# Kernel optimization log

Measured on AMD Instinct MI355X. Metric: run time of the kernel, lower is better.

Reference implementation:

```python
"""Two-layer hybrid bidirectional encoder trunk with sandwich RMSNorm.

Even layers: one combined input projection feeds two parallel head groups,
  A = differential attention with ALiBi and B = multi-head latent attention
  with a decoupled rotary key. Each group is multiplied by its own SiLU gate
  path, the two are concatenated and sent through one output projection.
Odd layers: one combined input projection feeds C = 2-D neighbourhood
  attention with a learned 2-D relative-position bias and D = grouped-query
  attention with RMS-normalised q/k and 2-D axial rotary positions, gated,
  concatenated, output-projected.
Every layer: x <- x + RMSNorm_post(mixer(RMSNorm_pre(x))).

Input  x: (BATCH, SEQ, D_MODEL) float32.  Output: (BATCH, SEQ, D_MODEL).
"""
import math
import jax, jax.numpy as jnp
from jax import lax
import numpy as np

D_MODEL = 2048
BATCH = 4
SEQ = 4096
DEPTH = 2

GRID_W = 64
Q_BLOCK = 128
NORM_EPS = 1e-6
ROPE_THETA = 10000.0
NEG_INF = -1e30

A_HEADS = 8
A_DQK = 64
A_DV = 2 * A_DQK
A_WIDTH = A_HEADS * A_DV
B_HEADS = 8
B_NOPE = 128
B_ROPE = 64
B_DV = 128
B_Q_RANK = 768
B_KV_RANK = 512
B_WIDTH = B_HEADS * B_DV
C_HEADS = 8
C_DH = 128
C_WIDTH = C_HEADS * C_DH
NA_KH = 8
NA_KW = 16
D_HEADS = 8
D_KV_HEADS = 2
D_DH = 128
D_WIDTH = D_HEADS * D_DH

EVEN_SPLITS = (A_HEADS * 2 * A_DQK, A_HEADS * 2 * A_DQK, A_WIDTH, A_WIDTH,
               B_Q_RANK, B_KV_RANK, B_ROPE, B_WIDTH)
ODD_SPLITS = (C_WIDTH, C_WIDTH, C_WIDTH, C_WIDTH,
              D_HEADS * D_DH, D_KV_HEADS * D_DH, D_KV_HEADS * D_DH, D_WIDTH)
EVEN_IN = sum(EVEN_SPLITS)
ODD_IN = sum(ODD_SPLITS)
N_EVEN = (DEPTH + 1) // 2
N_ODD = DEPTH // 2


def rms_norm(x, gain):
    xf = x.astype(jnp.float32)
    y = xf * lax.rsqrt(jnp.mean(xf * xf, axis=-1, keepdims=True) + NORM_EPS)
    return (y * gain.astype(jnp.float32)).astype(x.dtype)


def split_cols(h, sizes):
    idx = np.cumsum(sizes)[:-1].tolist()
    return jnp.split(h, idx, axis=-1)


def rope(x, pos):
    half = x.shape[-1] // 2
    inv = ROPE_THETA ** (-jnp.arange(half, dtype=jnp.float32) / half)
    ang = pos.astype(jnp.float32)[:, None] * inv[None, :]
    shape = (1, x.shape[1]) + (1,) * (x.ndim - 3) + (half,)
    cos, sin = jnp.cos(ang).reshape(shape), jnp.sin(ang).reshape(shape)
    xf = x.astype(jnp.float32)
    x1, x2 = xf[..., :half], xf[..., half:]
    return jnp.concatenate([x1 * cos - x2 * sin, x1 * sin + x2 * cos], axis=-1).astype(x.dtype)


def axial_rope(x, row, col):
    half = x.shape[-1] // 2
    return jnp.concatenate([rope(x[..., :half], row), rope(x[..., half:], col)], axis=-1)


def to_blocks(t):
    b, s = t.shape[:2]
    return jnp.moveaxis(t.reshape((b, s // Q_BLOCK, Q_BLOCK) + t.shape[2:]), 1, 0)


def from_blocks(t):
    t = jnp.moveaxis(t, 0, 1)
    return t.reshape((t.shape[0], t.shape[1] * t.shape[2]) + t.shape[3:])


def diff_attention(q, k, v, lam, subln, lambda_init):
    b, s = q.shape[:2]
    q = q.reshape(b, s, A_HEADS, 2, A_DQK)
    k = k.reshape(b, s, A_HEADS, 2, A_DQK)
    v = v.reshape(b, s, A_HEADS, A_DV)
    pos = jnp.arange(s, dtype=jnp.float32)
    slopes = 2.0 ** (-8.0 * jnp.arange(1, A_HEADS + 1, dtype=jnp.float32) / A_HEADS)
    scale = A_DQK ** -0.5

    def block(args):
        qb, pb = args
        sc = jnp.einsum('bqhmd,bkhmd->bhmqk', qb, k).astype(jnp.float32) * scale
        alibi = -slopes[:, None, None] * jnp.abs(pb[:, None] - pos[None, :])[None]
        p = jax.nn.softmax(sc + alibi[None, :, None], axis=-1)
        w = p[:, :, 0] - lam * p[:, :, 1]
        return jnp.einsum('bhqk,bkhd->bqhd', w.astype(v.dtype), v)

    o = from_blocks(lax.map(block, (to_blocks(q), pos.reshape(-1, Q_BLOCK))))
    o = rms_norm(o, subln) * (1.0 - lambda_init)
    return o.reshape(b, s, A_WIDTH)


def latent_attention(cq, ckv, k_rope, q_norm, w_uq, kv_norm, w_ukv):
    b, s = cq.shape[:2]
    pos = jnp.arange(s)
    q = (rms_norm(cq, q_norm) @ w_uq).reshape(b, s, B_HEADS, B_NOPE + B_ROPE)
    q_nope, q_pe = q[..., :B_NOPE], rope(q[..., B_NOPE:], pos)
    kv = (rms_norm(ckv, kv_norm) @ w_ukv).reshape(b, s, B_HEADS, B_NOPE + B_DV)
    k_nope, v = kv[..., :B_NOPE], kv[..., B_NOPE:]
    k_pe = rope(k_rope, pos)
    scale = (B_NOPE + B_ROPE) ** -0.5

    def block(args):
        qn, qp = args
        sc = (jnp.einsum('bqhd,bkhd->bhqk', qn, k_nope)
              + jnp.einsum('bqhr,bkr->bhqk', qp, k_pe))
        p = jax.nn.softmax(sc.astype(jnp.float32) * scale, axis=-1)
        return jnp.einsum('bhqk,bkhd->bqhd', p.astype(v.dtype), v)

    o = from_blocks(lax.map(block, (to_blocks(q_nope), to_blocks(q_pe))))
    return o.reshape(b, s, B_WIDTH)


def neighbourhood_attention(q, k, v, rpb):
    b, s = q.shape[:2]
    rows = s // GRID_W
    kh = min(NA_KH, rows)
    scale = C_DH ** -0.5
    qg = q.reshape(b, rows, GRID_W, C_HEADS, C_DH)
    kg = k.reshape(b, rows, GRID_W, C_HEADS, C_DH)
    vg = v.reshape(b, rows, GRID_W, C_HEADS, C_DH)
    r = jnp.arange(rows)
    r0 = jnp.clip(r - kh // 2, 0, rows - kh)
    row_idx = r0[:, None] + jnp.arange(kh)[None, :]
    kb = kg[:, row_idx]
    vb = vg[:, row_idx]
    c = jnp.arange(GRID_W)
    c0 = jnp.clip(c - NA_KW // 2, 0, GRID_W - NA_KW)
    col_in = (c[None, :] >= c0[:, None]) & (c[None, :] < c0[:, None] + NA_KW)
    dr = row_idx - r[:, None] + NA_KH - 1
    dc = jnp.clip(c[None, :] - c[:, None], -(NA_KW - 1), NA_KW - 1) + NA_KW - 1
    bias = rpb[:, dr[:, None, :, None], dc[None, :, None, :]]
    sc = jnp.einsum('brqhd,brkwhd->bhrqkw', qg, kb).astype(jnp.float32) * scale + bias[None]
    sc = jnp.where(col_in[:, None, :], sc, NEG_INF)
    p = jax.nn.softmax(sc, axis=(-2, -1))
    o = jnp.einsum('bhrqkw,brkwhd->brqhd', p.astype(vb.dtype), vb)
    return o.reshape(b, s, C_WIDTH)


def axial_gqa(q, k, v, q_norm, k_norm):
    b, s = q.shape[:2]
    t = jnp.arange(s)
    row, col = t // GRID_W, t % GRID_W
    q = axial_rope(rms_norm(q.reshape(b, s, D_HEADS, D_DH), q_norm), row, col)
    k = axial_rope(rms_norm(k.reshape(b, s, D_KV_HEADS, D_DH), k_norm), row, col)
    q = q.reshape(b, s, D_KV_HEADS, D_HEADS // D_KV_HEADS, D_DH)
    v = v.reshape(b, s, D_KV_HEADS, D_DH)
    scale = D_DH ** -0.5

    def block(qb):
        sc = jnp.einsum('bqhgd,bkhd->bhgqk', qb, k).astype(jnp.float32) * scale
        p = jax.nn.softmax(sc, axis=-1)
        return jnp.einsum('bhgqk,bkhd->bqhgd', p.astype(v.dtype), v)

    o = from_blocks(lax.map(block, to_blocks(q)))
    return o.reshape(b, s, D_WIDTH)


def even_mixer(h, w_in, w_out, lq1, lk1, lq2, lk2, subln, q_norm, w_uq, kv_norm, w_ukv, lambda_init):
    qa, ka, va, ga, cq, ckv, kr, gb = split_cols(h @ w_in, EVEN_SPLITS)
    lam = (jnp.exp(jnp.sum(lq1.astype(jnp.float32) * lk1.astype(jnp.float32)))
           - jnp.exp(jnp.sum(lq2.astype(jnp.float32) * lk2.astype(jnp.float32))) + lambda_init)
    oa = diff_attention(qa, ka, va, lam, subln, lambda_init) * jax.nn.silu(ga)
    ob = latent_attention(cq, ckv, kr, q_norm, w_uq, kv_norm, w_ukv) * jax.nn.silu(gb)
    return jnp.concatenate([oa, ob], axis=-1) @ w_out


def odd_mixer(h, w_in, w_out, rpb, q_norm, k_norm):
    qc, kc, vc, gc, qd, kd, vd, gd = split_cols(h @ w_in, ODD_SPLITS)
    oc = neighbourhood_attention(qc, kc, vc, rpb) * jax.nn.silu(gc)
    od = axial_gqa(qd, kd, vd, q_norm, k_norm) * jax.nn.silu(gd)
    return jnp.concatenate([oc, od], axis=-1) @ w_out


def setup_inputs(seed: int = 0) -> dict:
    key = jax.random.key(seed)
    ks = jax.random.split(key, 20)

    def nrm(k, shape, scale):
        return jax.random.normal(k, shape, jnp.float32) * scale

    def gain(k, shape):
        return 1.0 + 0.02 * jax.random.normal(k, shape, jnp.float32)

    return {
        "x": nrm(ks[0], (BATCH, SEQ, D_MODEL), 1.0),
        "pre_norm": gain(ks[1], (DEPTH, D_MODEL)),
        "post_norm": gain(ks[2], (DEPTH, D_MODEL)),
        "even_w_in": nrm(ks[3], (N_EVEN, D_MODEL, EVEN_IN), D_MODEL ** -0.5),
        "even_w_out": nrm(ks[4], (N_EVEN, A_WIDTH + B_WIDTH, D_MODEL), (A_WIDTH + B_WIDTH) ** -0.5),
        "diff_lambda_q1": nrm(ks[5], (N_EVEN, A_DQK), 0.1),
        "diff_lambda_k1": nrm(ks[6], (N_EVEN, A_DQK), 0.1),
        "diff_lambda_q2": nrm(ks[7], (N_EVEN, A_DQK), 0.1),
        "diff_lambda_k2": nrm(ks[8], (N_EVEN, A_DQK), 0.1),
        "diff_subln": gain(ks[9], (N_EVEN, A_DV)),
        "mla_q_norm": gain(ks[10], (N_EVEN, B_Q_RANK)),
        "mla_w_uq": nrm(ks[11], (N_EVEN, B_Q_RANK, B_HEADS * (B_NOPE + B_ROPE)), B_Q_RANK ** -0.5),
        "mla_kv_norm": gain(ks[12], (N_EVEN, B_KV_RANK)),
        "mla_w_ukv": nrm(ks[13], (N_EVEN, B_KV_RANK, B_HEADS * (B_NOPE + B_DV)), B_KV_RANK ** -0.5),
        "odd_w_in": nrm(ks[14], (N_ODD, D_MODEL, ODD_IN), D_MODEL ** -0.5),
        "odd_w_out": nrm(ks[15], (N_ODD, C_WIDTH + D_WIDTH, D_MODEL), (C_WIDTH + D_WIDTH) ** -0.5),
        "na_rpb": nrm(ks[16], (N_ODD, C_HEADS, 2 * NA_KH - 1, 2 * NA_KW - 1), 0.1),
        "gqa_q_norm": gain(ks[17], (N_ODD, D_DH)),
        "gqa_k_norm": gain(ks[18], (N_ODD, D_DH)),
    }


def reference(x, pre_norm, post_norm, even_w_in, even_w_out, diff_lambda_q1, diff_lambda_k1,
              diff_lambda_q2, diff_lambda_k2, diff_subln, mla_q_norm, mla_w_uq, mla_kv_norm,
              mla_w_ukv, odd_w_in, odd_w_out, na_rpb, gqa_q_norm, gqa_k_norm):
    for layer in range(DEPTH):
        i = layer // 2
        h = rms_norm(x, pre_norm[layer])
        if layer % 2 == 0:
            lambda_init = 0.8 - 0.6 * math.exp(-0.3 * layer)
            m = even_mixer(h, even_w_in[i], even_w_out[i], diff_lambda_q1[i], diff_lambda_k1[i],
                           diff_lambda_q2[i], diff_lambda_k2[i], diff_subln[i], mla_q_norm[i],
                           mla_w_uq[i], mla_kv_norm[i], mla_w_ukv[i], lambda_init)
        else:
            m = odd_mixer(h, odd_w_in[i], odd_w_out[i], na_rpb[i], gqa_q_norm[i], gqa_k_norm[i])
        x = x + rms_norm(m, post_norm[layer])
    return x
```

## Files before the change

kernel.hip:

```cpp
#include <hip/hip_runtime.h>
#include <hip/hip_bf16.h>
#include <cstdio>
#include <cstdint>
#include <cmath>
__device__ __forceinline__ int fresh_tid() { int t = threadIdx.x; asm volatile("" : "+v"(t)); return t; }
namespace pg8 {
#define PG8_LAS __attribute__((address_space(3)))
typedef unsigned short bf16_t;
typedef short bf16x8 __attribute__((ext_vector_type(8)));
typedef float f32x4 __attribute__((ext_vector_type(4)));
typedef unsigned u32x4 __attribute__((ext_vector_type(4)));
constexpr int BM = 256, BK = 64, HALF = 128, HTB = HALF * BK * 2  , STAGE_BYTES = 8 * HTB, NXCD = 8, WGM = 8;

__host__ __device__ __forceinline__ int lds_byte(int r, int c) { const int st = (r >> 4) * 2 + (c >> 5), rr = r & 15, cc = c & 31, ob = rr * 64 + cc * 2; return st * 1024 + (ob ^ (((ob >> 9) & 1) << 5)); }
__host__ __device__ __forceinline__ void stage_rc(int b, int& R, int& C) { const int st = b / 1024, sb = b % 1024, swz = sb ^ (((sb >> 9) & 1) << 5); R = (st >> 1) * 16 + swz / 64; C = (st & 1) * 32 + (swz % 64) / 2; }
__host__ __device__ __forceinline__ int perm32(int rho) { const int n = rho >> 4, i = rho & 15; return 8 * (i >> 2) + 4 * n + (i & 3); }

struct Unit { int pm, pn; };
struct Gemm { const bf16_t* A; const bf16_t* Bt; int M, N, K, lda; };

struct StaticOrder {
    int nM, nN, nwg, G, c;
    __host__ __device__ void init(int M, int N, int G_, int c_) { nM = M / BM; nN = N / BM; nwg = nM * nN; G = G_; c = c_; }
    __host__ __device__ bool next(int i, Unit& u) const {
// ... 183 lines not shown
    if constexpr (!ALIGN_EPI) { if (wr == 0) PG8_BAR; }
    PG8_BAR;
    if constexpr (Epi::AFTER_DRAIN) { E.fused(acc, cur, wr, wc, fr, fq, lds, wid, lane); S.done(cur); }
#undef PG8_SA
#undef PG8_SB
#undef PG8_STAGE
#undef PG8_LDA
#undef PG8_LDB
#undef PG8_MMA
#undef PG8_WAIT_V
#undef PG8_WAIT_L
#undef PG8_BAR
#undef PG8_SCHED
}
}
#ifndef GEMM_SP2
#define GEMM_SP2 true
#endif
#ifndef GEMM_ALIGN
#define GEMM_ALIGN true
#endif
#ifndef SINGLE_LAUNCH
#define SINGLE_LAUNCH 1
#endif
constexpr int NB = 4, SEQ = 4096, DM = 2048, MTOK = NB * SEQ;
constexpr int NIN = 6656;
constexpr float EPS = 1e-6f, LOG2E = 1.4426950408889634f;
constexpr int E_QA = 0, E_KA = 1024, E_VA = 2048, E_GA = 3072, E_CQ = 4096, E_CKV = 4864, E_GB = 5376, E_KR = 6400;
constexpr int O_QC = 0, O_KC = 1024, O_VC = 2048, O_GC = 3072, O_QD = 4096, O_KD = 5120, O_VD = 5376, O_GD = 5632;
constexpr int QMW = 1536, KVW = 2048;
constexpr int SSLD = 20;

constexpr size_t MiB = 1u << 20;
constexpr size_t WS_CTL = 0, CTL_ZERO_BYTES = 1 * MiB;
constexpr size_t WS_TAB = 1 * MiB;
constexpr size_t WS_RSS = 2 * MiB;
constexpr size_t WS_SSQ = 4 * MiB;
constexpr size_t WS_CONST = 6 * MiB;
constexpr size_t WS_WIN0 = 8 * MiB, WS_WOUT0 = 34 * MiB, WS_WUQ = 42 * MiB, WS_WUKV = 45 * MiB, WS_WIN1 = 47 * MiB, WS_WOUT1 = 73 * MiB;
constexpr size_t WS_XN = 96 * MiB;
constexpr size_t WS_KVM = WS_XN;
constexpr size_t WS_H1 = 160 * MiB;
constexpr size_t WS_MB = WS_H1;
constexpr size_t WS_QM = 368 * MiB;
constexpr size_t WS_X1B = 368 * MiB;
constexpr size_t WS_ATT = 432 * MiB;
constexpr size_t WS_KPE = 496 * MiB;
constexpr size_t WS_KG = 498 * MiB;
constexpr size_t WS_END = 506 * MiB;
constexpr int CW_BAR = 4096, CW_KMAX = 8192, CW_QCTR = 12288;

constexpr int RING_OFF = 0, RING_BYTES = 131072;
constexpr int LDSCTL_OFF = RING_BYTES, MISC_OFF = LDSCTL_OFF + 320;
constexpr int LDS_BYTES = 147456;
constexpr int NWAVES = 8;

#define GAS __attribute__((address_space(1)))
#define LAS __attribute__((address_space(3)))
typedef unsigned short bf16;
typedef unsigned v4u __attribute__((ext_vector_type(4)));
typedef unsigned v2u __attribute__((ext_vector_type(2)));
typedef float f32x4 __attribute__((ext_vector_type(4)));
typedef float f32x2 __attribute__((ext_vector_type(2)));
typedef GAS unsigned gu32;
#define RLX_AGENT __ATOMIC_RELAXED, __HIP_MEMORY_SCOPE_AGENT
#define LDS_WAIT() asm volatile("s_waitcnt lgkmcnt(0)" ::: "memory")
#define VM_WAIT() asm volatile("s_waitcnt vmcnt(0)" ::: "memory")
// ... 59 lines not shown
    if (threadIdx.x == 0) {
        unsigned* bar = b.bar;
        __builtin_amdgcn_s_waitcnt(0);
        unsigned nloc = b.st[0], nx = b.st[1];
        if (nloc == 0u) { xcd_barrier_complete(bar, b.x, nloc, nx); b.st[0] = nloc; b.st[1] = nx; }
        const unsigned old = xb_add(&bar[XB_XSUB(b.x)], 1u);
        const unsigned gen = old / nloc;
        if (old + 1u == (gen + 1u) * nloc) {
            __builtin_amdgcn_fence(__ATOMIC_RELEASE, "agent");
            asm volatile("s_waitcnt vmcnt(0)" ::: "memory");
            const unsigned og = xb_add(&bar[XB_TOP], 1u);
            const unsigned tg = og / nx;
            if (og + 1u == (tg + 1u) * nx) xb_add(&bar[XB_TOPGEN], 1u);
            else XB_SPIN(xb_ld(&bar[XB_TOPGEN]) == tg, bar);
            __builtin_amdgcn_fence(__ATOMIC_ACQUIRE, "agent");
            xb_add(&bar[XB_XGEN(b.x)], 1u);
            asm volatile("s_waitcnt vmcnt(0)" ::: "memory");
        } else {
            XB_SPIN(xb_ld(&bar[XB_XGEN(b.x)]) == gen, bar);
            __builtin_amdgcn_fence(__ATOMIC_ACQUIRE, "agent");
            asm volatile("s_waitcnt vmcnt(0)" ::: "memory");
        }
    }
    __syncthreads();
}


#ifndef FA_PVP
#define FA_PVP 0
#endif
#ifndef FA_SETPRIO
#define FA_SETPRIO 0
#endif
namespace fa {
typedef short bf16x8 __attribute__((ext_vector_type(8)));
typedef short s16x4 __attribute__((ext_vector_type(4)));
typedef float f32x16 __attribute__((ext_vector_type(16)));
typedef unsigned u32x4 __attribute__((ext_vector_type(4)));
constexpr int R_V = 0, R_K1 = 49152, R_K2 = 98304;
constexpr int L_WS = 122880, L_RPB = 124928, L_QMAX = 127488, L_END = 127552;
constexpr int SHM_V = 16384, SHM_K1 = 16384, SHM_K2 = 8192;
constexpr float THR2 = 8.f;
#define FA_SBAR() __builtin_amdgcn_sched_barrier(0)
#define FA_KSWZ(row, colB) ((row) * 256 + ((colB) ^ (((row) & 15) << 4)))
#define FA_K2SWZ(row, ch) ((row) * 128 + ((((ch) ^ ((row) >> 1)) & 7) << 4))
__device__ __forceinline__ int crow(int r, int hi) { return (r & 3) + 8 * (r >> 2) + 4 * hi; }
template <int X> __device__ __forceinline__ float swz_xor(float v) { return __int_as_float(__builtin_amdgcn_ds_swizzle(__float_as_int(v), (X << 10) | 0x1f)); }
__device__ __forceinline__ unsigned cvtpk(float lo, float hi) { unsigned r; asm volatile("v_cvt_pk_bf16_f32 %0, %1, %2" : "=v"(r) : "v"(lo), "v"(hi)); return r; }
__device__ __forceinline__ bf16x8 pack8(const float* f) { u32x4 w = {cvtpk(f[0], f[1]), cvtpk(f[2], f[3]), cvtpk(f[4], f[5]), cvtpk(f[6], f[7])}; return __builtin_bit_cast(bf16x8, w); }
__device__ __forceinline__ void unpack8(bf16x8 v, float* f) { const u32x4 w = __builtin_bit_cast(u32x4, v);
    f[0] = __uint_as_float(w.x << 16); f[1] = __uint_as_float(w.x & 0xffff0000u); f[2] = __uint_as_float(w.y << 16); f[3] = __uint_as_float(w.y & 0xffff0000u);
    f[4] = __uint_as_float(w.z << 16); f[5] = __uint_as_float(w.z & 0xffff0000u); f[6] = __uint_as_float(w.w << 16); f[7] = __uint_as_float(w.w & 0xffff0000u); }

__device__ __forceinline__ void partialSM(f32x16& p0, f32x16& p1, float& m_reg, float& alpha) {
    float pmax = p0[0];
#pragma unroll
    for (int r = 1; r < 16; ++r) pmax = fmaxf(pmax, p0[r]);
#pragma unroll
    for (int r = 0; r < 16; ++r) pmax = fmaxf(pmax, p1[r]);
    { auto rr = __builtin_amdgcn_permlane32_swap(__float_as_uint(pmax), __float_as_uint(pmax), false, false); pmax = fmaxf(__uint_as_float(rr[0]), __uint_as_float(rr[1])); }
    const bool keep = __all(pmax - m_reg <= THR2); const float mx = fmaxf(m_reg, pmax), mn = keep ? m_reg : mx;
    alpha = keep ? 1.f : __builtin_amdgcn_exp2f(m_reg - mx); m_reg = mn;
#pragma unroll
    for (int r = 0; r < 16; ++r) { p0[r] -= mn; p1[r] -= mn; }
#pragma unroll
    for (int r = 0; r < 16; ++r) p0[r] = __builtin_amdgcn_exp2f(p0[r]);
}
__device__ __forceinline__ void finishSM(f32x16& p0, f32x16& p1, float alpha, float& l_reg, bf16x8& pa0, bf16x8& pa1, bf16x8& pa2, bf16x8& pa3) {
#pragma unroll
    for (int r = 0; r < 16; ++r) p1[r] = __builtin_amdgcn_exp2f(p1[r]);
    float ps = 0;
#pragma unroll
    for (int r = 0; r < 16; ++r) ps += p0[r];
#pragma unroll
    for (int r = 0; r < 16; ++r) ps += p1[r];
    { auto rr = __builtin_amdgcn_permlane32_swap(__float_as_uint(ps), __float_as_uint(ps), false, false); ps = __uint_as_float(rr[0]) + __uint_as_float(rr[1]); }
    l_reg = l_reg * alpha + ps;
#define FA_PK4(P, BASE, OUT) do { unsigned a0 = cvtpk(P[BASE + 0], P[BASE + 1]), a1 = cvtpk(P[BASE + 2], P[BASE + 3]);   \
    unsigned b0 = cvtpk(P[BASE + 4], P[BASE + 5]), b1 = cvtpk(P[BASE + 6], P[BASE + 7]);                              \
    auto r0 = __builtin_amdgcn_permlane32_swap(a0, b0, false, false); auto r1 = __builtin_amdgcn_permlane32_swap(a1, b1, false, false); \
    u32x4 w = {r0[0], r1[0], r0[1], r1[1]}; OUT = __builtin_bit_cast(bf16x8, w); } while (0)
    FA_PK4(p0, 0, pa0); FA_PK4(p0, 8, pa1); FA_PK4(p1, 0, pa2); FA_PK4(p1, 8, pa3);
#undef FA_PK4
}
template <int D1, int D2>
__device__ __forceinline__ void qkt(f32x16& p0, f32x16& p1, const char* K1s, const char* K2s, const bf16x8* qr, int r32, int hi) {
    if (FA_SETPRIO) __builtin_amdgcn_s_setprio(1);
#pragma unroll
    for (int d0 = 0; d0 < D1 / 16; ++d0) { const int cb = (d0 * 16 + hi * 8) * 2;
        const bf16x8 b0 = *reinterpret_cast<const bf16x8*>(K1s + FA_KSWZ(r32, cb));
        const bf16x8 b1 = *reinterpret_cast<const bf16x8*>(K1s + FA_KSWZ(32 + r32, cb));
        p0 = __builtin_amdgcn_mfma_f32_32x32x16_bf16(b0, qr[d0], p0, 0, 0, 0);
        p1 = __builtin_amdgcn_mfma_f32_32x32x16_bf16(b1, qr[d0], p1, 0, 0, 0); }
#pragma unroll
    for (int d0 = 0; d0 < D2 / 16; ++d0) { const int ch = 2 * d0 + hi;
        const bf16x8 b0 = *reinterpret_cast<const bf16x8*>(K2s + FA_K2SWZ(r32, ch));
        const bf16x8 b1 = *reinterpret_cast<const bf16x8*>(K2s + FA_K2SWZ(32 + r32, ch));
        p0 = __builtin_amdgcn_mfma_f32_32x32x16_bf16(b0, qr[D1 / 16 + d0], p0, 0, 0, 0);
        p1 = __builtin_amdgcn_mfma_f32_32x32x16_bf16(b1, qr[D1 / 16 + d0], p1, 0, 0, 0); }
    if (FA_SETPRIO) __builtin_amdgcn_s_setprio(0);
}
__device__ __forceinline__ int v_st(int k, int c) { const int kk = (k & ~0xC) | ((k & 4) << 1) | ((k & 8) >> 1); return ((kk >> 3) * 4 + (c >> 5)) * 512 + ((kk & 7) * 32 + (c & 31)) * 2; }
__device__ __forceinline__ int v_rd_base(int lane) { return ((lane & 3) << 3) | (((lane >> 2) & 3) << 6) | (((lane >> 4) & 1) << 5) | (((lane >> 5) & 1) << 8); }
constexpr int v_rd_off(int d0, int ks, int half) { return d0 * 512 + ks * 4096 + half * 2048; }
template <int OFF> __device__ __forceinline__ s16x4 tr_read(int vb) { s16x4 r; asm volatile("ds_read_b64_tr_b16 %0, %1 offset:%2" : "=&v"(r) : "v"(vb), "i"(OFF) : "memory"); return r; }
template <int D0> __device__ __forceinline__ void pv_one(f32x16& od, int vb, bf16x8 pa0, bf16x8 pa1, bf16x8 pa2, bf16x8 pa3) {
    const s16x4 l0 = tr_read<v_rd_off(D0, 0, 0)>(vb), h0 = tr_read<v_rd_off(D0, 0, 1)>(vb), l1 = tr_read<v_rd_off(D0, 1, 0)>(vb), h1 = tr_read<v_rd_off(D0, 1, 1)>(vb);
    const s16x4 l2 = tr_read<v_rd_off(D0, 2, 0)>(vb), h2 = tr_read<v_rd_off(D0, 2, 1)>(vb), l3 = tr_read<v_rd_off(D0, 3, 0)>(vb), h3 = tr_read<v_rd_off(D0, 3, 1)>(vb);
    asm volatile("s_waitcnt lgkmcnt(0)" ::: "memory"); FA_SBAR();
    if (FA_SETPRIO) __builtin_amdgcn_s_setprio(1);
#define FA_PK(L, H) (bf16x8){L[0], L[1], L[2], L[3], H[0], H[1], H[2], H[3]}
    od = __builtin_amdgcn_mfma_f32_32x32x16_bf16(pa0, FA_PK(l0, h0), od, 0, 0, 0);
    od = __builtin_amdgcn_mfma_f32_32x32x16_bf16(pa1, FA_PK(l1, h1), od, 0, 0, 0);
    od = __builtin_amdgcn_mfma_f32_32x32x16_bf16(pa2, FA_PK(l2, h2), od, 0, 0, 0);
    od = __builtin_amdgcn_mfma_f32_32x32x16_bf16(pa3, FA_PK(l3, h3), od, 0, 0, 0);
    if (FA_SETPRIO) __builtin_amdgcn_s_setprio(0);
#undef FA_PK
}
__device__ __forceinline__ void pv_d0(f32x16* o, int vb, bf16x8 pa0, bf16x8 pa1, bf16x8 pa2, bf16x8 pa3) {
    pv_one<0>(o[0], vb, pa0, pa1, pa2, pa3); pv_one<1>(o[1], vb, pa0, pa1, pa2, pa3); pv_one<2>(o[2], vb, pa0, pa1, pa2, pa3); pv_one<3>(o[3], vb, pa0, pa1, pa2, pa3);
}

typedef __amdgpu_buffer_rsrc_t rsrc_t;
__device__ __forceinline__ rsrc_t mk_rsrc(const void* p, unsigned bytes) { return __builtin_amdgcn_make_buffer_rsrc((void*)p, 0, (int)bytes, 0x00020000); }
constexpr unsigned OUT_BYTES = (unsigned)MTOK * DM * 4u, WS_BYTES = (unsigned)WS_END;
constexpr unsigned OF_H1 = (unsigned)WS_H1, OF_ATT = (unsigned)WS_ATT, OF_KVM = (unsigned)WS_KVM, OF_KPE = (unsigned)WS_KPE, OF_KG = (unsigned)WS_KG;
typedef int i32x4 __attribute__((ext_vector_type(4)));
__device__ __forceinline__ bf16x8 bload16(rsrc_t r, unsigned voff, unsigned soff) { return __builtin_bit_cast(bf16x8, __builtin_amdgcn_raw_buffer_load_b128(r, voff, soff, 0)); }
template <int D0> __device__ __forceinline__ void pv_rd(int vb, s16x4 (&l)[4], s16x4 (&h)[4]) {
    l[0] = tr_read<v_rd_off(D0, 0, 0)>(vb); h[0] = tr_read<v_rd_off(D0, 0, 1)>(vb); l[1] = tr_read<v_rd_off(D0, 1, 0)>(vb); h[1] = tr_read<v_rd_off(D0, 1, 1)>(vb);
    l[2] = tr_read<v_rd_off(D0, 2, 0)>(vb); h[2] = tr_read<v_rd_off(D0, 2, 1)>(vb); l[3] = tr_read<v_rd_off(D0, 3, 0)>(vb); h[3] = tr_read<v_rd_off(D0, 3, 1)>(vb);
}
__device__ __forceinline__ void pv_mm(f32x16& od, const s16x4 (&l)[4], const s16x4 (&h)[4], bf16x8 pa0, bf16x8 pa1, bf16x8 pa2, bf16x8 pa3) {
#define FA_PK(L, H) (bf16x8){L[0], L[1], L[2], L[3], H[0], H[1], H[2], H[3]}
    od = __builtin_amdgcn_mfma_f32_32x32x16_bf16(pa0, FA_PK(l[0], h[0]), od, 0, 0, 0);
    od = __builtin_amdgcn_mfma_f32_32x32x16_bf16(pa1, FA_PK(l[1], h[1]), od, 0, 0, 0);
    od = __builtin_amdgcn_mfma_f32_32x32x16_bf16(pa2, FA_PK(l[2], h[2]), od, 0, 0, 0);
    od = __builtin_amdgcn_mfma_f32_32x32x16_bf16(pa3, FA_PK(l[3], h[3]), od, 0, 0, 0);
#undef FA_PK
}
__device__ __forceinline__ void pv_d0p(f32x16* o, int vb, bf16x8 pa0, bf16x8 pa1, bf16x8 pa2, bf16x8 pa3) {
    s16x4 la[4], ha[4], lb[4], hb[4];
// ... 3 lines not shown
    asm volatile("s_waitcnt lgkmcnt(8)" ::: "memory"); FA_SBAR(); pv_mm(o[1], lb, hb, pa0, pa1, pa2, pa3); FA_SBAR();
    pv_rd<3>(vb, lb, hb);
    asm volatile("s_waitcnt lgkmcnt(8)" ::: "memory"); FA_SBAR(); pv_mm(o[2], la, ha, pa0, pa1, pa2, pa3); FA_SBAR();
    asm volatile("s_waitcnt lgkmcnt(0)" ::: "memory"); FA_SBAR(); pv_mm(o[3], lb, hb, pa0, pa1, pa2, pa3);
}

struct CoreP {
    rsrc_t K1; unsigned oK1;
    rsrc_t K2; unsigned oK2;
    rsrc_t V; unsigned oV;
    int NT;
    float slope2; int qrel0;
    int R0, rlo;
};
template <int MODE, int D1, int D2, int LDK1, int LDK2, int LDV, bool PVP = false>
__device__ __forceinline__ void attn_core_r(const bf16x8* qr, const CoreP& P, f32x16 (&o)[4], float& l_reg, char* lds) {
    const int tid = fresh_tid(), lane = tid & 63, wid = __builtin_amdgcn_readfirstlane(tid >> 6), r32 = lane & 31, hi = lane >> 5;
    char* V_lds = lds + R_V; char* K1_lds = lds + R_K1; char* K2_lds = lds + R_K2;
    float* wsf = (float*)(lds + L_WS) + wid * 64; float* al_l = wsf + 32;
    float m_reg = -1e30f; l_reg = 0.f;
#pragma unroll
    for (int d = 0; d < 4; ++d) o[d] = f32x16{};
    const int sr = tid >> 4, sc = (tid & 15) * 8, vst0 = v_st(sr, sc), vst1 = v_st(32 + sr, sc), k2r = tid >> 3, k2c = tid & 7;
    struct { bf16x8 vs0, vs1, ka0, ka1, kb; } st;
    const unsigned voffV = (unsigned)((sr * LDV + sc) * 2), voffK1 = (unsigned)((sr * LDK1 + sc) * 2), voffK2 = (unsigned)((k2r * LDK2 + k2c * 8) * 2);
#define FR_SLOAD(k0) do { const unsigned vo_ = P.oV + (unsigned)(k0) * (LDV * 2); st.vs0 = bload16(P.V, voffV, vo_); st.vs1 = bload16(P.V, voffV, vo_ + 32 * LDV * 2); \
    if constexpr (D1 > 0) { const unsigned ko_ = P.oK1 + (unsigned)(k0) * (LDK1 * 2); st.ka0 = bload16(P.K1, voffK1, ko_); st.ka1 = bload16(P.K1, voffK1, ko_ + 32 * LDK1 * 2); } \
    if constexpr (D2 > 0) { st.kb = bload16(P.K2, voffK2, P.oK2 + (unsigned)(k0) * (LDK2 * 2)); } } while (0)
#define FR_SWRITE(sl) do { *(bf16x8*)(V_lds + (sl) * SHM_V + vst0) = st.vs0; *(bf16x8*)(V_lds + (sl) * SHM_V + vst1) = st.vs1; \
    if constexpr (D1 > 0) { *(bf16x8*)(K1_lds + (sl) * SHM_K1 + FA_KSWZ(sr, sc * 2)) = st.ka0; *(bf16x8*)(K1_lds + (sl) * SHM_K1 + FA_KSWZ(32 + sr, sc * 2)) = st.ka1; } \
    if constexpr (D2 > 0) { *(bf16x8*)(K2_lds + (sl) * SHM_K2 + FA_K2SWZ(k2r, k2c)) = st.kb; } } while (0)
#define FR_RESC(a) do { if (__any((a) < 1.f)) { if (hi == 0) al_l[r32] = (a); asm volatile("s_waitcnt lgkmcnt(0)" ::: "memory"); \
    _Pragma("unroll") for (int d = 0; d < 4; ++d) _Pragma("unroll") for (int r = 0; r < 16; ++r) o[d][r] *= al_l[crow(r, hi)]; } } while (0)
    const int qrel = P.qrel0 + wid * 32 + r32;
    const int na_rq = P.R0 + (wid >> 1), na_lo = min(max(na_rq - 4, 0), 56) - P.rlo;
#define FR_INB(t) true
  \
#define FR_BIAS(P0, P1, t) do { if constexpr (MODE == 0) { float fb = (float)((t) * 64 + 4 * hi - qrel); asm volatile("" : "+v"(fb)); \
        _Pragma("unroll") for (int r = 0; r < 16; ++r) { const float c = (float)((r & 3) + 8 * (r >> 2)); P0[r] = -P.slope2 * fabsf(fb + c); P1[r] = -P.slope2 * fabsf(fb + 32.f + c); } } } while (0)
#define FR_QKT(P0, P1, sl, t) do { \
    if constexpr (MODE != 0) { P0 = f32x16{}; P1 = f32x16{}; } \
    qkt<D1, D2>(P0, P1, K1_lds + (sl) * SHM_K1, K2_lds + (sl) * SHM_K2, qr, r32, hi); \
    if constexpr (MODE == 3) { const int kr = P.rlo + (t); int l3 = lane; asm volatile("" : "+v"(l3)); \
        const int hi3 = l3 >> 5, cq3 = (wid & 1) * 32 + (l3 & 31), c03 = min(max(cq3 - 8, 0), 48); \
        if ((t) < na_lo || (t) >= na_lo + 8) { _Pragma("unroll") for (int r = 0; r < 16; ++r) { P0[r] = -INFINITY; P1[r] = -INFINITY; } } \
        else { const float* rp = (const float*)(lds + L_RPB) + 64 + (kr - na_rq + 7) * 32 - cq3 + 15 + 4 * hi3; const int tb = 4 * hi3 - c03; \
        _Pragma("unroll") for (int r = 0; r < 16; ++r) { const int cr = (r & 3) + 8 * (r >> 2); \
            P0[r] = ((unsigned)(tb + cr) < 16u) ? P0[r] + rp[cr] : -INFINITY; P1[r] = ((unsigned)(tb + cr + 32) < 16u) ? P1[r] + rp[cr + 32] : -INFINITY; } } } \
    } while (0)
    f32x16 pA0, pA1, pB0, pB1; float alA = 1.f, alB = 1.f; bf16x8 pa0, pa1, pa2, pa3; const int NT = P.NT;
    int s_prev = 0, s_cur = 1, s_next = 2;
#define FR_HALF(t, X0, X1, ALX, Y0, Y1, ALY) do { \
    FA_SBAR(); if (FR_INB(t)) FR_QKT(X0, X1, s_cur, t); \
    if (FR_INB((t) - 1)) finishSM(Y0, Y1, ALY, l_reg, pa0, pa1, pa2, pa3); FA_SBAR(); \
    if ((t) + 1 < NT) { FR_SWRITE(s_next); if ((t) + 2 < NT) FR_SLOAD(((t) + 2) * 64); } FA_SBAR(); \
    FR_BIAS(Y0, Y1, (t) + 1); \
    if (FR_INB((t) - 1)) { if constexpr (PVP) pv_d0p(o, vb0 + s_prev * SHM_V, pa0, pa1, pa2, pa3); else pv_d0(o, vb0 + s_prev * SHM_V, pa0, pa1, pa2, pa3); } \
    if (FR_INB(t)) { partialSM(X0, X1, m_reg, ALX); FR_RESC(ALX); } \
    __syncthreads(); { const int s_ = s_prev; s_prev = s_cur; s_cur = s_next; s_next = s_; } } while (0)
#define FR_TAIL(Y0, Y1, ALY) do { if (FR_INB(NT - 1)) { finishSM(Y0, Y1, ALY, l_reg, pa0, pa1, pa2, pa3); FA_SBAR(); const int vb0 = (int)(uintptr_t)V_lds + v_rd_base(fresh_tid() & 63);     if constexpr (PVP) pv_d0p(o, vb0 + s_prev * SHM_V, pa0, pa1, pa2, pa3); else pv_d0(o, vb0 + s_prev * SHM_V, pa0, pa1, pa2, pa3); } } while (0)
    FR_SLOAD(0); FR_SWRITE(0);
    if (NT > 1) { FR_SLOAD(64); FR_SWRITE(1); }
    __syncthreads();
    FR_BIAS(pA0, pA1, 0);
    if (FR_INB(0)) { FR_QKT(pA0, pA1, 0, 0); partialSM(pA0, pA1, m_reg, alA); }
    FR_BIAS(pB0, pB1, 1);
    if (NT > 2) FR_SLOAD(128);
    const int vb0 = (int)(uintptr_t)V_lds + v_rd_base(fresh_tid() & 63);
    int t = 1;
#pragma clang loop unroll(disable)
    for (; t + 1 < NT; t += 2) { FR_HALF(t, pB0, pB1, alB, pA0, pA1, alA); FR_HALF(t + 1, pA0, pA1, alA, pB0, pB1, alB); }
    if (t < NT) { FR_HALF(t, pB0, pB1, alB, pA0, pA1, alA); FR_TAIL(pB0, pB1, alB); }
    else { { const int s_ = s_prev; (void)s_; } FR_TAIL(pA0, pA1, alA); }
    asm volatile("s_waitcnt vmcnt(0) lgkmcnt(0)" ::: "memory"); __syncthreads();
#undef FR_SLOAD
#undef FR_SWRITE
#undef FR_RESC
#undef FR_INB
#undef FR_QKT
#undef FR_BIAS
#undef FR_HALF
#undef FR_TAIL
}
__device__ __forceinline__ void row_inv(float l_reg, float* rli, char* lds, int wid, int r32, int hi) {
    float* li_l = (float*)(lds + L_WS) + wid * 64;
    if (hi == 0) li_l[r32] = l_reg; asm volatile("s_waitcnt lgkmcnt(0)" ::: "memory");
#pragma unroll
    for (int r = 0; r < 16; ++r) rli[r] = __builtin_amdgcn_rcpf(li_l[crow(r, hi)]);
}
__device__ __forceinline__ float silu_f(float x) { return x * __builtin_amdgcn_rcpf(1.0f + __builtin_amdgcn_exp2f(-1.4426950408889634f * x)); }
__device__ __forceinline__ float bfv(bf16 u) { return __uint_as_float((unsigned)u << 16); }
__device__ __forceinline__ bf16 f2b(float f) { unsigned u = __builtin_bit_cast(unsigned, f); return (bf16)((u + 0x7fffu + ((u >> 16) & 1u)) >> 16); }

template <int NQ> __device__ __forceinline__ float unit_qmax2(const bf16x8* qr, char* lds, int wid) {
    float ss = 0.f;
#pragma unroll
    for (int d0 = 0; d0 < NQ; ++d0) { float f[8]; unpack8(qr[d0], f);
#pragma unroll
        for (int j = 0; j < 8; ++j) ss = fmaf(f[j], f[j], ss); }
    { auto rr = __builtin_amdgcn_permlane32_swap(__float_as_uint(ss), __float_as_uint(ss), false, false); ss = __uint_as_float(rr[0]) + __uint_as_float(rr[1]); }
    ss = fmaxf(ss, swz_xor<1>(ss)); ss = fmaxf(ss, swz_xor<2>(ss)); ss = fmaxf(ss, swz_xor<4>(ss)); ss = fmaxf(ss, swz_xor<8>(ss)); ss = fmaxf(ss, swz_xor<16>(ss));
    float* qm = (float*)(lds + L_QMAX);
    qm[wid] = ss; asm volatile("s_waitcnt lgkmcnt(0)" ::: "memory"); __syncthreads();
    float m = qm[0];
#pragma unroll
    for (int w = 1; w < 8; ++w) m = fmaxf(m, qm[w]);
    return m;
}
constexpr int KM_DIFF = 0, KM_WORDS = 64;
struct Ptrs { const bf16* H1; const bf16* QM; const bf16* KVM; const bf16* KPE; const bf16* KG; bf16* ATT; const f32x2* TAB; const float* consts; const float* subln; const float* qnorm; const float* rpb; float* dscr; const unsigned* kmax; const unsigned char* ws; };

constexpr int STG_PITCH = 272, STG_WAVE = 32 * STG_PITCH;
template <int LDG, int LDO, bool SEG2 = false>
__device__ __forceinline__ void store_gated(const f32x16 (&o)[4], const float* rli, rsrc_t G, unsigned gB, unsigned oB, char* lds) { const rsrc_t O = G;
    const int tid = fresh_tid(), lane = tid & 63, wid = __builtin_amdgcn_readfirstlane(tid >> 6), r32 = lane & 31, hi = lane >> 5;
    char* stg = lds + wid * STG_WAVE;
#pragma unroll
    for (int r = 0; r < 16; ++r)
#pragma unroll
        for (int d0 = 0; d0 < 4; ++d0) *(bf16*)(stg + crow(r, hi) * STG_PITCH + (d0 * 32 + r32) * 2) = f2b(o[d0][r] * rli[r]);
    const int rl = lane >> 4, ch = lane & 15;
    const unsigned vG = gB + (unsigned)((rl * LDG + ch * 8) * 2), vO = oB + (unsigned)((rl * LDO + ch * 8) * 2);
    u32x4 gv[8];
#pragma unroll
    for (int i = 0; i < 8; ++i) gv[i] = __builtin_bit_cast(u32x4, __builtin_amdgcn_raw_buffer_load_b128(G, vG, ((4 * i + ((SEG2 && i >= 4) ? 48 : 0)) * LDG) * 2, 0));
    asm volatile("s_waitcnt lgkmcnt(0)" ::: "memory");
#pragma unroll
    for (int i = 0; i < 8; ++i) { const u32x4 ov = *(const u32x4*)(stg + (4 * i + rl) * STG_PITCH + ch * 16); u32x4 w;
#pragma unroll
        for (int e = 0; e < 4; ++e) { const float a0 = __uint_as_float(ov[e] << 16), a1 = __uint_as_float(ov[e] & 0xffff0000u), g0 = __uint_as_float(gv[i][e] << 16), g1 = __uint_as_float(gv[i][e] & 0xffff0000u);
            w[e] = cvtpk(a0 * silu_f(g0), a1 * silu_f(g1)); }
        __builtin_amdgcn_raw_buffer_store_b128(__builtin_bit_cast(i32x4, w), O, vO, ((4 * i + ((SEG2 && i >= 4) ? 48 : 0)) * LDO) * 2, 0); }
    __syncthreads();
}

__device__ __forceinline__ void unit_diff(const Ptrs& A, int b, int h, int qb, char* lds) {
    int tid = fresh_tid(), lane = tid & 63, wid = __builtin_amdgcn_readfirstlane(tid >> 6), r32 = lane & 31, hi = lane >> 5; long row0 = (long)b * SEQ + qb * 256 + wid * 32;
    const rsrc_t DSr = mk_rsrc(A.dscr, OUT_BYTES); unsigned voffD = 0;
    f32x16 o[4]; float l_reg; float rli[16];
#pragma clang loop unroll(disable)
    for (int mp = 0; mp < 2; ++mp) {
        bf16x8 qr[4]; const bf16* qp = A.H1 + (row0 + r32) * NIN + E_QA + h * 128 + mp * 64 + hi * 8;
#pragma unroll
        for (int d0 = 0; d0 < 4; ++d0) qr[d0] = *(const bf16x8*)(qp + d0 * 16);
        CoreP P; P.K1 = mk_rsrc(A.ws, WS_BYTES); P.oK1 = 0; P.K2 = P.K1; P.oK2 = OF_H1 + (unsigned)((b * SEQ * NIN + E_KA + h * 128 + mp * 64) * 2); P.V = P.K1; P.oV = OF_H1 + (unsigned)((b * SEQ * NIN + E_VA + h * 128) * 2);
        P.slope2 = exp2f(-(float)(h + 1)) * LOG2E; P.R0 = 0; P.rlo = 0;
        { const float q2 = unit_qmax2<4>(qr, lds, wid), k2 = __uint_as_float(__hip_atomic_load(A.kmax + KM_DIFF + (b * 8 + h) * 2 + mp, __ATOMIC_RELAXED, __HIP_MEMORY_SCOPE_AGENT));
          const float B = sqrtf(q2 * k2); float dsk = (B < 1e4f) ? (2.f * B + 40.f) / P.slope2 : 1e6f; dsk = fminf(dsk, 1e6f);
          const int q0 = qb * 256; int lo = max((int)floorf(((float)q0 - dsk) * (1.f / 64)), 0), hi_t = min((int)floorf(((float)(q0 + 255) + dsk) * (1.f / 64)), 63);
          lo = __builtin_amdgcn_readfirstlane(lo); hi_t = __builtin_amdgcn_readfirstlane(hi_t);
          P.NT = hi_t - lo + 1; P.qrel0 = q0 - lo * 64; P.oK2 += (unsigned)(lo * 64 * NIN * 2); P.oV += (unsigned)(lo * 64 * NIN * 2); }
        attn_core_r<0, 0, 64, 8, NIN, NIN, (FA_PVP & 1) != 0>(qr, P, o, l_reg, lds);
        tid = fresh_tid(); lane = tid & 63; wid = __builtin_amdgcn_readfirstlane(tid >> 6); r32 = lane & 31; hi = lane >> 5;
// ... 373 lines not shown
                  else p0_transpose_item(args.in[15], DM, DM, WOUT1, DM / 32, scr, it - I_IN, lane, MapId{0, 1.f}, nullptr); } } }
    }
    SEAM(1);
    if (IN(2)) {
        PHASE_IDS();
        for (int e = gt; e < MTOK * 32; e += NGT) { const int tok = e >> 5, i = e & 31; const unsigned w = *(const unsigned*)(H1 + (size_t)tok * NIN + E_KR + 2 * i);
            const f32x2 cs = TAB[(tok % SEQ) * 32 + i]; const float x1 = bflo(w), x2 = bfhi(w); *(unsigned*)(KPE + (size_t)tok * 64 + 2 * i) = pk2(x1 * cs.x - x2 * cs.y, x1 * cs.y + x2 * cs.x); }
        { float mx = 0.f; int curb = -1;
          for (int m0 = gw; m0 < MTOK; m0 += 4 * NGW) { v4u w0[4], w1[4];
#pragma unroll
              for (int u = 0; u < 4; ++u) { const int mt = m0 + u * NGW; if (mt < MTOK) { const bf16* kp = H1 + (size_t)mt * NIN + E_KA + 16 * lane; w0[u] = *(const v4u*)kp; w1[u] = *(const v4u*)(kp + 8); } else { w0[u] = (v4u){0u, 0u, 0u, 0u}; w1[u] = w0[u]; } }
#pragma unroll
              for (int u = 0; u < 4; ++u) { const int mt = m0 + u * NGW; if (mt < MTOK) { const int b = mt / SEQ;
                  if (b != curb) { if (curb >= 0 && (lane & 3) == 0) atomicMax(KMAX + fa::KM_DIFF + curb * 16 + (lane >> 2), __float_as_uint(mx)); mx = 0.f; curb = b; }
                  float ss = 0.f;
#pragma unroll
                  for (int e = 0; e < 4; ++e) { ss += bflo(w0[u][e]) * bflo(w0[u][e]) + bfhi(w0[u][e]) * bfhi(w0[u][e]); ss += bflo(w1[u][e]) * bflo(w1[u][e]) + bfhi(w1[u][e]) * bfhi(w1[u][e]); }
                  ss += __shfl_xor(ss, 1); ss += __shfl_xor(ss, 2); mx = fmaxf(mx, ss); } } }
          if (curb >= 0 && (lane & 3) == 0) atomicMax(KMAX + fa::KM_DIFF + curb * 16 + (lane >> 2), __float_as_uint(mx)); }
        { pg8::Gemm g{H1 + E_CQ, WUQ, MTOK, QMW, 768, NIN}; pg8::StaticOrder S; S.init(MTOK, QMW, F.G, (int)blockIdx.x);
          pg8::EpiOut E{QM, QMW, SSQ, SSLD, 12, 1.f / 768, EPS, nullptr, 0, 0, 0, nullptr};
          pg8::gemm_phase<pg8::EpiOut, pg8::StaticOrder, GEMM_ALIGN, GEMM_SP2>(F.lds + RING_OFF, g, S, E); }
        { pg8::Gemm g{H1 + E_CKV, WUKV, MTOK, KVW, 512, NIN}; pg8::SplitOrder S; S.init(MTOK, KVW, F.G, (int)blockIdx.x); S.nlo = F.G / 2; S.lo = 1; S.hi = 3;
          pg8::EpiOut E{KVM, KVW, SSQ + 12, SSLD, 8, 1.f / 512, EPS, nullptr, 0, 0, 0, nullptr};
          if (F.G == 256) pg8::gemm_phase<pg8::EpiOut, pg8::SplitOrder, GEMM_ALIGN, GEMM_SP2>(F.lds + RING_OFF, g, S, E);
          else { pg8::StaticOrder S0; S0.init(MTOK, KVW, F.G, (int)(F.G - 1 - blockIdx.x)); pg8::gemm_phase<pg8::EpiOut, pg8::StaticOrder, GEMM_ALIGN, GEMM_SP2>(F.lds + RING_OFF, g, S0, E); } }
    }
    SEAM(2);
    if (IN(3)) {
        PHASE_IDS();
        const fa::Ptrs A{H1, QM, KVM, KPE, KG, ATT, TAB, CONSTS, args.in[9], args.in[17], args.in[16], args.out, KMAX, ws};
        unsigned* QC = (unsigned*)(ws + WS_CTL) + CW_QCTR; volatile LAS unsigned* qslot = F.MISC + 16;
        const int q0 = (F.vcu * 8) / F.G;
        if (tid == 0) qslot[1] = 0u;
        {   for (;;) {
                int z = 0; asm volatile("" : "+v"(z));
                const int t_ = fresh_tid(), lane = t_ & 63, wave = __builtin_amdgcn_readfirstlane(t_ >> 6);
                if (wave == 0) {
                    int got = -1;
                    const int own_dry = __builtin_amdgcn_readfirstlane((int)qslot[z + 1]);
                    if (!own_dry) { unsigned v = 0; if (lane == 0) v = atomicAdd(QC + 64 * q0, 1u); v = (unsigned)__builtin_amdgcn_readfirstlane((int)v); if (v < 128u) got = q0 * 128 + (int)v; else if (lane == 0) qslot[z + 1] = 1u; }
                    if (got < 0) {
                        for (;;) { unsigned head = 128u; if (lane < 8) head = __hip_atomic_load(QC + 64 * ((q0 + lane) & 7), __ATOMIC_RELAXED, __HIP_MEMORY_SCOPE_AGENT);
                            const unsigned long long m_ = __ballot((lane < 8) && (head < 128u)); if (m_ == 0ull) break;
                            const int qk = (q0 + (__ffsll((long long)m_) - 1)) & 7; unsigned v = 0; if (lane == 0) v = atomicAdd(QC + 64 * qk, 1u); v = (unsigned)__builtin_amdgcn_readfirstlane((int)v);
                            if (v < 128u) { got = qk * 128 + (int)v; break; } } }
                    if (lane == 0) qslot[z] = (unsigned)got; }
                __syncthreads();
                const int code = __builtin_amdgcn_readfirstlane((int)qslot[z]);
                __syncthreads();
                if (code < 0) break;
                const int queue = code >> 7, idx = code & 127;
                int type, h, qbl;
                if (idx < 32) { type = 0; h = 7 - (idx >> 3); qbl = idx & 7; } else if (idx < 96) { type = 1; h = (idx - 32) >> 3; qbl = (idx - 32) & 7; } else { type = 0; h = 3 - ((idx - 96) >> 3); qbl = (idx - 96) & 7; }
                const int b = queue >> 1, qb = (queue & 1) * 8 + qbl;
                if (type == 0) fa::unit_diff(A, b, h, qb, (char*)lds + RING_OFF);
                else fa::unit_mla(A, b, h, qb, (char*)lds + RING_OFF);
            } }
    }
    SEAM(3);
    if (IN(4)) {
        pg8::Gemm g{ATT, WOUT0, MTOK, DM, DM, DM}; pg8::StaticOrder S; S.init(MTOK, DM, F.G, (int)blockIdx.x);
        pg8::EpiOut E{MB, DM, nullptr, 0, 0, 0.f, 0.f, RSS, 32, 0, 8, nullptr};
        pg8::gemm_phase<pg8::EpiOut, pg8::StaticOrder, GEMM_ALIGN, GEMM_SP2>(F.lds + RING_OFF, g, S, E);
    }
    SEAM(4);
    if (IN(5)) {
        PHASE_IDS();
        { int mm = gw; for (; mm + NGW < MTOK; mm += 2 * NGW) resid_rows<2, true, false, true>(x, MB, RSS, args.in[2], args.in[1] + DM, X1B, XN, mm, NGW, lane);
          if (mm < MTOK) resid_rows<1, true, false, true>(x, MB, RSS, args.in[2], args.in[1] + DM, X1B, XN, mm, NGW, lane); }
    }
    SEAM(5);
    if (IN(6)) {
        pg8::Gemm g{XN, WIN1, MTOK, NIN, DM, DM}; pg8::StaticOrder S; S.init(MTOK, NIN, F.G, (int)blockIdx.x);
        pg8::EpiOut E{H1, NIN, nullptr, 0, 0, 0.f, 0.f, nullptr, 0, 0, 0, nullptr};
        pg8::gemm_phase<pg8::EpiOut, pg8::StaticOrder, GEMM_ALIGN, GEMM_SP2>(F.lds + RING_OFF, g, S, E);
    }
    SEAM(6);
    if (IN(7)) {
        PHASE_IDS();
        const int hh = lane >> 5, i = lane & 31; const float* kn = args.in[18];
        const float g0 = kn[i], g1 = kn[i + 32], g2 = kn[i + 64], g3 = kn[i + 96];
        for (int m0 = gw; m0 < MTOK; m0 += 4 * NGW) {
            float a[4][4]; f32x2 c1[4], c2[4];
#pragma unroll
// ... 68 lines not shown
```

Before: 2.398 ms.

## Compute ALiBi bias via MFMA for far tiles and simplify queue work-stealing

For the differential-attention ALiBi bias, key tiles lying entirely left or right of a wave's query rows now get their linear bias from a rank-3 MFMA product on split-bf16 slope operands, replacing the per-element fabs/multiply loop. The FA work distributor now iterates the eight queues in order with one atomicAdd per unit, replacing the ballot-based steal search. The control-region zeroing shrinks to 64 KiB, and the output store uses the packed bf16 convert. New compile flags for PV dependency and sched barriers are added but off by default. The MFMA bias relies on split-bf16 precision being sufficient, and the simpler queue walk may hit exhausted counters more often.

```diff
diff --git a/kernel.hip b/kernel.hip
--- a/kernel.hip
+++ b/kernel.hip
@@ -239,7 +239,7 @@
 constexpr int SSLD = 20;
 
 constexpr size_t MiB = 1u << 20;
-constexpr size_t WS_CTL = 0, CTL_ZERO_BYTES = 1 * MiB;
+constexpr size_t WS_CTL = 0, CTL_ZERO_BYTES = 64 * 1024;
 constexpr size_t WS_TAB = 1 * MiB;
 constexpr size_t WS_RSS = 2 * MiB;
 constexpr size_t WS_SSQ = 4 * MiB;
@@ -365,6 +365,15 @@
 #ifndef FA_SETPRIO
 #define FA_SETPRIO 0
 #endif
+#ifndef FA_PVDEP
+#define FA_PVDEP 0
+#endif
+#ifndef FA_NOSB
+#define FA_NOSB 0
+#endif
+#ifndef FA_MBIAS
+#define FA_MBIAS 1
+#endif
 namespace fa {
 typedef short bf16x8 __attribute__((ext_vector_type(8)));
 typedef short s16x4 __attribute__((ext_vector_type(4)));
@@ -380,6 +389,8 @@
 __device__ __forceinline__ int crow(int r, int hi) { return (r & 3) + 8 * (r >> 2) + 4 * hi; }
 template <int X> __device__ __forceinline__ float swz_xor(float v) { return __int_as_float(__builtin_amdgcn_ds_swizzle(__float_as_int(v), (X << 10) | 0x1f)); }
 __device__ __forceinline__ unsigned cvtpk(float lo, float hi) { unsigned r; asm volatile("v_cvt_pk_bf16_f32 %0, %1, %2" : "=v"(r) : "v"(lo), "v"(hi)); return r; }
+typedef __bf16 bf2c __attribute__((ext_vector_type(2))); typedef float f2c __attribute__((ext_vector_type(2)));
+__device__ __forceinline__ unsigned cvtpk_c(float lo, float hi) { return __builtin_bit_cast(unsigned, __builtin_convertvector((f2c){lo, hi}, bf2c)); }
 __device__ __forceinline__ bf16x8 pack8(const float* f) { u32x4 w = {cvtpk(f[0], f[1]), cvtpk(f[2], f[3]), cvtpk(f[4], f[5]), cvtpk(f[6], f[7])}; return __builtin_bit_cast(bf16x8, w); }
 __device__ __forceinline__ void unpack8(bf16x8 v, float* f) { const u32x4 w = __builtin_bit_cast(u32x4, v);
     f[0] = __uint_as_float(w.x << 16); f[1] = __uint_as_float(w.x & 0xffff0000u); f[2] = __uint_as_float(w.y << 16); f[3] = __uint_as_float(w.y & 0xffff0000u);
@@ -438,9 +449,10 @@
 constexpr int v_rd_off(int d0, int ks, int half) { return d0 * 512 + ks * 4096 + half * 2048; }
 template <int OFF> __device__ __forceinline__ s16x4 tr_read(int vb) { s16x4 r; asm volatile("ds_read_b64_tr_b16 %0, %1 offset:%2" : "=&v"(r) : "v"(vb), "i"(OFF) : "memory"); return r; }
 template <int D0> __device__ __forceinline__ void pv_one(f32x16& od, int vb, bf16x8 pa0, bf16x8 pa1, bf16x8 pa2, bf16x8 pa3) {
-    const s16x4 l0 = tr_read<v_rd_off(D0, 0, 0)>(vb), h0 = tr_read<v_rd_off(D0, 0, 1)>(vb), l1 = tr_read<v_rd_off(D0, 1, 0)>(vb), h1 = tr_read<v_rd_off(D0, 1, 1)>(vb);
-    const s16x4 l2 = tr_read<v_rd_off(D0, 2, 0)>(vb), h2 = tr_read<v_rd_off(D0, 2, 1)>(vb), l3 = tr_read<v_rd_off(D0, 3, 0)>(vb), h3 = tr_read<v_rd_off(D0, 3, 1)>(vb);
-    asm volatile("s_waitcnt lgkmcnt(0)" ::: "memory"); FA_SBAR();
+    s16x4 l0 = tr_read<v_rd_off(D0, 0, 0)>(vb), h0 = tr_read<v_rd_off(D0, 0, 1)>(vb), l1 = tr_read<v_rd_off(D0, 1, 0)>(vb), h1 = tr_read<v_rd_off(D0, 1, 1)>(vb);
+    s16x4 l2 = tr_read<v_rd_off(D0, 2, 0)>(vb), h2 = tr_read<v_rd_off(D0, 2, 1)>(vb), l3 = tr_read<v_rd_off(D0, 3, 0)>(vb), h3 = tr_read<v_rd_off(D0, 3, 1)>(vb);
+    if (FA_PVDEP) asm volatile("s_waitcnt lgkmcnt(0)" : "+v"(l0), "+v"(h0), "+v"(l1), "+v"(h1), "+v"(l2), "+v"(h2), "+v"(l3), "+v"(h3) :: "memory");
+    else { asm volatile("s_waitcnt lgkmcnt(0)" ::: "memory"); FA_SBAR(); }
     if (FA_SETPRIO) __builtin_amdgcn_s_setprio(1);
 #define FA_PK(L, H) (bf16x8){L[0], L[1], L[2], L[3], H[0], H[1], H[2], H[3]}
     od = __builtin_amdgcn_mfma_f32_32x32x16_bf16(pa0, FA_PK(l0, h0), od, 0, 0, 0);
@@ -510,12 +522,25 @@
     if constexpr (D2 > 0) { *(bf16x8*)(K2_lds + (sl) * SHM_K2 + FA_K2SWZ(k2r, k2c)) = st.kb; } } while (0)
 #define FR_RESC(a) do { if (__any((a) < 1.f)) { if (hi == 0) al_l[r32] = (a); asm volatile("s_waitcnt lgkmcnt(0)" ::: "memory"); \
     _Pragma("unroll") for (int d = 0; d < 4; ++d) _Pragma("unroll") for (int r = 0; r < 16; ++r) o[d][r] *= al_l[crow(r, hi)]; } } while (0)
-    const int qrel = P.qrel0 + wid * 32 + r32;
+    const int qw = P.qrel0 + wid * 32, qrel = qw + r32;
+    const unsigned lm0 = hi ? 0u : 0xffffffffu;
+    const float s_hi_f = __uint_as_float(cvtpk_c(P.slope2, 0.f) << 16), s_lo_f = P.slope2 - s_hi_f;
+    const unsigned ws_pk = cvtpk_c(s_hi_f, s_lo_f);
+    bf16x8 ab0, ab1;
+    { const unsigned kk0_ = cvtpk_c((float)r32, (float)r32), kk1_ = cvtpk_c((float)(32 + r32), (float)(32 + r32)), s256_ = cvtpk_c(256.f * s_hi_f, 256.f * s_lo_f);
+      const u32x4 a0_ = {kk0_ & lm0, s256_ & lm0, ws_pk & lm0, 0u}, a1_ = {kk1_ & lm0, s256_ & lm0, ws_pk & lm0, 0u}; ab0 = __builtin_bit_cast(bf16x8, a0_); ab1 = __builtin_bit_cast(bf16x8, a1_); }
     const int na_rq = P.R0 + (wid >> 1), na_lo = min(max(na_rq - 4, 0), 56) - P.rlo;
 #define FR_INB(t) true
   \
-#define FR_BIAS(P0, P1, t) do { if constexpr (MODE == 0) { float fb = (float)((t) * 64 + 4 * hi - qrel); asm volatile("" : "+v"(fb)); \
-        _Pragma("unroll") for (int r = 0; r < 16; ++r) { const float c = (float)((r & 3) + 8 * (r >> 2)); P0[r] = -P.slope2 * fabsf(fb + c); P1[r] = -P.slope2 * fabsf(fb + 32.f + c); } } } while (0)
+  \
+#define FR_BIAS(P0, P1, t) do { if constexpr (MODE == 0) { const int k0_ = (t) * 64; \
+    if (FA_MBIAS && (k0_ + 63 <= qw || k0_ >= qw + 31)) { const bool left_ = (k0_ + 63 <= qw); const int d_ = qrel - k0_; \
+        float na_ = (float)(d_ >> 8), nb_ = (float)(d_ & 255); if (left_) { na_ = -na_; nb_ = -nb_; } \
+        const unsigned w0_ = left_ ? ws_pk : (ws_pk ^ 0x80008000u), w1_ = cvtpk_c(na_, na_), w2_ = cvtpk_c(nb_, nb_); \
+        const u32x4 bw_ = {w0_ & lm0, w1_ & lm0, w2_ & lm0, 0u}; const bf16x8 bb_ = __builtin_bit_cast(bf16x8, bw_); \
+        P0 = __builtin_amdgcn_mfma_f32_32x32x16_bf16(ab0, bb_, f32x16{}, 0, 0, 0); P1 = __builtin_amdgcn_mfma_f32_32x32x16_bf16(ab1, bb_, f32x16{}, 0, 0, 0); } \
+    else { float fb = (float)((t) * 64 + 4 * hi - qrel); asm volatile("" : "+v"(fb)); \
+        _Pragma("unroll") for (int r = 0; r < 16; ++r) { const float c = (float)((r & 3) + 8 * (r >> 2)); P0[r] = -P.slope2 * fabsf(fb + c); P1[r] = -P.slope2 * fabsf(fb + 32.f + c); } } } } while (0)
 #define FR_QKT(P0, P1, sl, t) do { \
     if constexpr (MODE != 0) { P0 = f32x16{}; P1 = f32x16{}; } \
     qkt<D1, D2>(P0, P1, K1_lds + (sl) * SHM_K1, K2_lds + (sl) * SHM_K2, qr, r32, hi); \
@@ -530,8 +555,8 @@
     int s_prev = 0, s_cur = 1, s_next = 2;
 #define FR_HALF(t, X0, X1, ALX, Y0, Y1, ALY) do { \
     FA_SBAR(); if (FR_INB(t)) FR_QKT(X0, X1, s_cur, t); \
-    if (FR_INB((t) - 1)) finishSM(Y0, Y1, ALY, l_reg, pa0, pa1, pa2, pa3); FA_SBAR(); \
-    if ((t) + 1 < NT) { FR_SWRITE(s_next); if ((t) + 2 < NT) FR_SLOAD(((t) + 2) * 64); } FA_SBAR(); \
+    if (FR_INB((t) - 1)) finishSM(Y0, Y1, ALY, l_reg, pa0, pa1, pa2, pa3); if (!(FA_NOSB & 1)) FA_SBAR(); \
+    if ((t) + 1 < NT) { FR_SWRITE(s_next); if ((t) + 2 < NT) FR_SLOAD(((t) + 2) * 64); } if (!(FA_NOSB & 2)) FA_SBAR(); \
     FR_BIAS(Y0, Y1, (t) + 1); \
     if (FR_INB((t) - 1)) { if constexpr (PVP) pv_d0p(o, vb0 + s_prev * SHM_V, pa0, pa1, pa2, pa3); else pv_d0(o, vb0 + s_prev * SHM_V, pa0, pa1, pa2, pa3); } \
     if (FR_INB(t)) { partialSM(X0, X1, m_reg, ALX); FR_RESC(ALX); } \
@@ -596,7 +621,7 @@
 #pragma unroll
     for (int r = 0; r < 16; ++r)
 #pragma unroll
-        for (int d0 = 0; d0 < 4; ++d0) *(bf16*)(stg + crow(r, hi) * STG_PITCH + (d0 * 32 + r32) * 2) = f2b(o[d0][r] * rli[r]);
+        for (int d0 = 0; d0 < 4; ++d0) { const float v_ = o[d0][r] * rli[r]; *(bf16*)(stg + crow(r, hi) * STG_PITCH + (d0 * 32 + r32) * 2) = (bf16)cvtpk(v_, v_); }
     const int rl = lane >> 4, ch = lane & 15;
     const unsigned vG = gB + (unsigned)((rl * LDG + ch * 8) * 2), vO = oB + (unsigned)((rl * LDO + ch * 8) * 2);
     u32x4 gv[8];
@@ -1036,25 +1061,14 @@
         const fa::Ptrs A{H1, QM, KVM, KPE, KG, ATT, TAB, CONSTS, args.in[9], args.in[17], args.in[16], args.out, KMAX, ws};
         unsigned* QC = (unsigned*)(ws + WS_CTL) + CW_QCTR; volatile LAS unsigned* qslot = F.MISC + 16;
         const int q0 = (F.vcu * 8) / F.G;
-        if (tid == 0) qslot[1] = 0u;
-        {   for (;;) {
+        for (int qq = 0; qq < 8; ++qq) { const int queue = (q0 + qq) & 7;
+            for (;;) {
                 int z = 0; asm volatile("" : "+v"(z));
-                const int t_ = fresh_tid(), lane = t_ & 63, wave = __builtin_amdgcn_readfirstlane(t_ >> 6);
-                if (wave == 0) {
-                    int got = -1;
-                    const int own_dry = __builtin_amdgcn_readfirstlane((int)qslot[z + 1]);
-                    if (!own_dry) { unsigned v = 0; if (lane == 0) v = atomicAdd(QC + 64 * q0, 1u); v = (unsigned)__builtin_amdgcn_readfirstlane((int)v); if (v < 128u) got = q0 * 128 + (int)v; else if (lane == 0) qslot[z + 1] = 1u; }
-                    if (got < 0) {
-                        for (;;) { unsigned head = 128u; if (lane < 8) head = __hip_atomic_load(QC + 64 * ((q0 + lane) & 7), __ATOMIC_RELAXED, __HIP_MEMORY_SCOPE_AGENT);
-                            const unsigned long long m_ = __ballot((lane < 8) && (head < 128u)); if (m_ == 0ull) break;
-                            const int qk = (q0 + (__ffsll((long long)m_) - 1)) & 7; unsigned v = 0; if (lane == 0) v = atomicAdd(QC + 64 * qk, 1u); v = (unsigned)__builtin_amdgcn_readfirstlane((int)v);
-                            if (v < 128u) { got = qk * 128 + (int)v; break; } } }
-                    if (lane == 0) qslot[z] = (unsigned)got; }
+                if (tid == 0) qslot[z] = atomicAdd(QC + 64 * queue, 1u);
                 __syncthreads();
-                const int code = __builtin_amdgcn_readfirstlane((int)qslot[z]);
+                const int idx = __builtin_amdgcn_readfirstlane((int)qslot[z]);
                 __syncthreads();
-                if (code < 0) break;
-                const int queue = code >> 7, idx = code & 127;
+                if (idx >= 128) break;
                 int type, h, qbl;
                 if (idx < 32) { type = 0; h = 7 - (idx >> 3); qbl = idx & 7; } else if (idx < 96) { type = 1; h = (idx - 32) >> 3; qbl = (idx - 32) & 7; } else { type = 0; h = 3 - ((idx - 96) >> 3); qbl = (idx - 96) & 7; }
                 const int b = queue >> 1, qb = (queue & 1) * 8 + qbl;
```

Result: no change. 2.360 ms (median of 2 runs) (-1.6%).
